# Optimization experiments

Hardware: AMD Instinct MI355X
Metric: run time of the kernel (lower is better)

Reference implementation:

```python
import math
import jax
import jax.numpy as jnp
from jax import lax
import numpy as np

D_MODEL = 1024
BATCH = 8
SEQ = 4096
DEPTH = 2
DEC_BATCH = 4
DEC_SEQ = 4096

N_META = 16
NORM_EPS = 1e-6
N_BRANCH = 4
BRANCH_WIDTH = D_MODEL // 2
D_FF = 4 * D_MODEL

HG_WIDTH = BRANCH_WIDTH
HG_HEAD_DIM = 128
HG_HEADS = HG_WIDTH // HG_HEAD_DIM
HG_CHUNK = 64
LB_FLOOR = 1e-20

SC_WIDTH = BRANCH_WIDTH
SC_KSIZE = 3

DA_HEADS = 4
DA_QK_DIM = 64
DA_V_DIM = 2 * DA_QK_DIM
DA_QK_WIDTH = DA_HEADS * 2 * DA_QK_DIM
DA_WIDTH = DA_HEADS * DA_V_DIM
ROPE_THETA = 500000.0
ROPE_DIM = DA_QK_DIM // 4
Q_BLOCK = 128
SUBLN_EPS = 1e-5

RW_WIDTH = BRANCH_WIDTH
RW_HEAD_DIM = 64
RW_HEADS = RW_WIDTH // RW_HEAD_DIM
RW_DECAY_RANK = 64
RW_ICLR_RANK = 64
RW_GATE_RANK = 128
RW_LNX_EPS = 64e-5
RW_SIZES = (RW_WIDTH, RW_WIDTH, RW_WIDTH, RW_DECAY_RANK, RW_DECAY_RANK, RW_ICLR_RANK, RW_ICLR_RANK, RW_GATE_RANK)
RW_COLS = sum(RW_SIZES)
IN_SIZES = (HG_WIDTH,) * 5 + (SC_WIDTH,) * 3 + (DA_QK_WIDTH, DA_QK_WIDTH, DA_WIDTH, RW_COLS)
N_IN = sum(IN_SIZES)


def _split(z, sizes):
    return jnp.split(z, [int(c) for c in np.cumsum(sizes)[:-1]], axis=-1)


def rms_norm(x, g, eps=NORM_EPS):
    xf = x.astype(jnp.float32)
    y = xf * lax.rsqrt(jnp.mean(xf * xf, axis=-1, keepdims=True) + eps)
    return (y * g.astype(jnp.float32)).astype(x.dtype)


def rope_partial(x, pos):
    half = ROPE_DIM // 2
    inv = ROPE_THETA ** (-jnp.arange(half, dtype=jnp.float32) / half)
    ang = pos[:, None] * inv[None, :]
    cos, sin = jnp.cos(ang), jnp.sin(ang)
    x1 = x[..., :half].astype(jnp.float32)
    x2 = x[..., half:ROPE_DIM].astype(jnp.float32)
    rot = jnp.concatenate([x1 * cos - x2 * sin, x2 * cos + x1 * sin], axis=-1).astype(x.dtype)
    return jnp.concatenate([rot, x[..., ROPE_DIM:]], axis=-1)


def centred_shift(u):
    up = jnp.pad(u, ((0, 0), (1, 1), (0, 0)))
    return 0.5 * (up[:, :-2] + up[:, 2:])


def gla_chunk_scan(q, k, logf, v):
    B, H, T, DK = q.shape
    DV = v.shape[-1]
    n = T // HG_CHUNK

    def to_chunks(a):
        return jnp.moveaxis(a.reshape(B, H, n, HG_CHUNK, a.shape[-1]), 2, 0)

    causal = jnp.tril(jnp.ones((HG_CHUNK, HG_CHUNK), dtype=bool))[:, :, None]

    def step(S, inp):
        qi, ki, gi, vi = inp
        b = jnp.cumsum(gi, axis=2)
        diff = b[:, :, :, None, :] - b[:, :, None, :, :]
        decay = jnp.where(causal, jnp.exp(jnp.where(causal, diff, 0.0)), 0.0)
        attn = jnp.einsum('bhtk,bhtsk,bhsk->bhts', qi, decay, ki)
        o = (jnp.einsum('bhts,bhsv->bhtv', attn, vi)
             + jnp.einsum('bhtk,bhkv->bhtv', qi * jnp.exp(b), S))
        b_last = b[:, :, -1:, :]
        S = (jnp.exp(b_last[:, :, 0, :, None]) * S
             + jnp.einsum('bhsk,bhsv->bhkv', ki * jnp.exp(b_last - b), vi))
        return S, o

    S0 = jnp.zeros((B, H, DK, DV), jnp.float32)
    _, o = lax.scan(step, S0, (to_chunks(q), to_chunks(k), to_chunks(logf), to_chunks(v)))
    return jnp.moveaxis(o, 0, 2).reshape(B, H, T, DV)


def hgrn2_mixer(q, f_fwd, f_bwd, i, g, lb, onorm_g):
    dt = q.dtype
    B, L, _ = q.shape
    pad = (-N_META) % HG_CHUNK

    def heads(t):
        t = jnp.pad(t.astype(jnp.float32), ((0, 0), (pad, 0), (0, 0)))
        return t.reshape(B, L + pad, HG_HEADS, HG_HEAD_DIM).transpose(0, 2, 1, 3)

    qh, vh = heads(q), heads(i)
    outs = []
    for d, f_raw in enumerate((f_fwd, f_bwd)):
        lb_d = lb[d].astype(jnp.float32)
        logf = jnp.logaddexp(jnp.log(jnp.maximum(lb_d, LB_FLOOR)),
                             jnp.log1p(-lb_d) + jax.nn.log_sigmoid(f_raw.astype(jnp.float32)))
        seqs = (qh, heads(-jnp.expm1(logf)), heads(logf), vh)
        if d == 1:
            seqs = tuple(jnp.flip(t, axis=2) for t in seqs)
        o = gla_chunk_scan(*seqs)
        if d == 1:
            o = jnp.flip(o, axis=2)
        outs.append(o)
    o = (outs[0] + outs[1]).transpose(0, 2, 1, 3)[:, pad:]
    o = rms_norm(o, onorm_g.reshape(HG_HEADS, HG_HEAD_DIM)).reshape(B, L, HG_WIDTH)
    return (o * jax.nn.silu(g.astype(jnp.float32))).astype(dt)


def shortconv_mixer(b, c, h, conv_w):
    L = h.shape[1]
    half = SC_KSIZE // 2
    u = jnp.pad(c * h, ((0, 0), (half, half), (0, 0)))
    y = u[:, 0:L] * conv_w[0]
    for j in range(1, SC_KSIZE):
        y = y + u[:, j:j + L] * conv_w[j]
    return (b * y).astype(h.dtype)


def diff_attention_mixer(q, k, v, qn_g, kn_g, lam_p, subln_g, lam_init, pos):
    dt = v.dtype
    B, L, _ = q.shape
    q = q.reshape(B, L, DA_HEADS, 2, DA_QK_DIM).transpose(0, 2, 3, 1, 4)
    k = k.reshape(B, L, DA_HEADS, 2, DA_QK_DIM).transpose(0, 2, 3, 1, 4)
    v = v.reshape(B, L, DA_HEADS, DA_V_DIM).transpose(0, 2, 1, 3)
    q = rope_partial(rms_norm(q, qn_g), pos) * (DA_QK_DIM ** -0.5)
    k = rope_partial(rms_norm(k, kn_g), pos)
    lam_p = lam_p.astype(jnp.float32)
    lam = jnp.exp(jnp.sum(lam_p[0] * lam_p[1])) - jnp.exp(jnp.sum(lam_p[2] * lam_p[3])) + lam_init
    n_blk = -(-L // Q_BLOCK)
    qp = jnp.pad(q, ((0, 0), (0, 0), (0, 0), (0, n_blk * Q_BLOCK - L), (0, 0)))
    qb = jnp.moveaxis(qp.reshape(B, DA_HEADS, 2, n_blk, Q_BLOCK, DA_QK_DIM), 3, 0)

    def block(qi):
        s = jnp.einsum('bhmqd,bhmkd->bhmqk', qi, k).astype(jnp.float32)
        p = jax.nn.softmax(s, axis=-1)
        w = p[:, :, 0] - lam * p[:, :, 1]
        return jnp.einsum('bhqk,bhkv->bhqv', w.astype(dt), v)

    o = lax.map(block, qb)
    o = jnp.moveaxis(o, 0, 2).reshape(B, DA_HEADS, n_blk * Q_BLOCK, DA_V_DIM)[:, :, :L]
    o = rms_norm(o, subln_g, SUBLN_EPS) * (1.0 - lam_init)
    return o.transpose(0, 2, 1, 3).reshape(B, L, DA_WIDTH).astype(dt)


def rwkv7_scan(r, w, k, v, kk, a):
    B, L, H, N = r.shape

    def step(S, inp):
        rt, wt, kt, vt, kkt, at = inp
        sa = jnp.einsum('bhvk,bhk->bhv', S, -kkt)
        S = (S * wt[:, :, None, :] + sa[..., None] * (kkt * at)[:, :, None, :]
             + vt[..., None] * kt[:, :, None, :])
        return S, jnp.einsum('bhvk,bhk->bhv', S, rt)

    xs = tuple(jnp.moveaxis(t, 1, 0) for t in (r, w, k, v, kk, a))
    _, o = lax.scan(step, jnp.zeros((B, H, N, N), jnp.float32), xs)
    return jnp.moveaxis(o, 0, 1)


def rwkv7_mixer(cols, mu, w0, w2, a0, a2, g2, k_k, k_a, r_k, lnx_g, lnx_b):
    dt = cols.dtype
    B, L, _ = cols.shape
    u = cols.astype(jnp.float32)
    xm = u + mu * (centred_shift(u) - u)
    r, k, v, wl_f, wl_b, al_f, al_b, gl = _split(xm, RW_SIZES)

    def heads(t):
        return t.reshape(B, L, RW_HEADS, RW_HEAD_DIM)

    kk = heads(k * k_k)
    kk = kk / jnp.maximum(jnp.sqrt(jnp.sum(kk * kk, axis=-1, keepdims=True)), 1e-12)
    rh, vh = heads(r), heads(v)
    outs, keys = [], []
    for d, (wl, al) in enumerate(((wl_f, al_f), (wl_b, al_b))):
        wlog = -jax.nn.softplus(-(w0[d] + jnp.tanh(wl) @ w2[d])) - 0.5
        decay = heads(jnp.exp(-jnp.exp(wlog)))
        a = jax.nn.sigmoid(a0[d] + al @ a2[d])
        kd = heads(k * (1.0 + (a - 1.0) * k_a))
        seqs = (rh, decay, kd, vh, kk, heads(a))
        if d == 1:
            seqs = tuple(jnp.flip(t, axis=1) for t in seqs)
        o = rwkv7_scan(*seqs)
        if d == 1:
            o = jnp.flip(o, axis=1)
        outs.append(o)
        keys.append(kd)
    o = outs[0] + outs[1]
    mean = jnp.mean(o, axis=-1, keepdims=True)
    var = jnp.mean(jnp.square(o - mean), axis=-1, keepdims=True)
    o = ((o - mean) * lax.rsqrt(var + RW_LNX_EPS)).reshape(B, L, RW_WIDTH) * lnx_g + lnx_b
    bonus = jnp.sum(rh * (keys[0] + keys[1]) * r_k, axis=-1, keepdims=True) * vh
    y = (o + bonus.reshape(B, L, RW_WIDTH)) * (jax.nn.sigmoid(gl) @ g2)
    return y.astype(dt)


def encoder_layer(x, l, p, lb, pos):
    B, L, _ = x.shape
    h = rms_norm(x, p['norm_mix_g'][l])
    z = h @ p['w_in'][l]
    hq, hf_f, hf_b, hi, hg, sb, sc, sh, dq, dk, dv, rw = _split(z, IN_SIZES)
    y_hg = hgrn2_mixer(hq, hf_f, hf_b, hi, hg, lb, p['hgrn_onorm_g'][l])
    y_sc = shortconv_mixer(sb, sc, sh, p['conv_w'][l])
    y_da = diff_attention_mixer(dq, dk, dv, p['diff_qnorm_g'][l], p['diff_knorm_g'][l],
                                p['diff_lambda'][l], p['diff_subln_g'][l],
                                0.8 - 0.6 * math.exp(-0.3 * l), pos)
    y_rw = rwkv7_mixer(rw, p['rwkv_mu'][l], p['rwkv_w0'][l], p['rwkv_w2'][l], p['rwkv_a0'][l],
                       p['rwkv_a2'][l], p['rwkv_g2'][l], p['rwkv_k_k'][l], p['rwkv_k_a'][l],
                       p['rwkv_r_k'][l], p['rwkv_lnx_g'][l], p['rwkv_lnx_b'][l])
    gates = jax.nn.sigmoid(h @ p['w_gate'][l]).reshape(B, L, N_BRANCH, D_MODEL)
    merged = gates[:, :, 0] * (y_hg @ p['branch_proj'][l, 0])
    for n, y_n in enumerate((y_sc, y_da, y_rw), start=1):
        merged = merged + gates[:, :, n] * (y_n @ p['branch_proj'][l, n])
    x = x + merged @ p['w_out'][l]
    h2 = rms_norm(x, p['norm_mlp_g'][l])
    x = x + jnp.square(jax.nn.relu(h2 @ p['mlp_w1'][l])) @ p['mlp_w2'][l]
    return x


def trunk(x, p):
    B, S, _ = x.shape
    meta = jnp.broadcast_to(p['meta_tokens'].astype(x.dtype)[None], (B, N_META, D_MODEL))
    h = jnp.concatenate([meta, x], axis=1)
    pos = jnp.arange(N_META + S, dtype=jnp.float32)
    sm = jax.nn.softmax(p['hgrn_lb_logits'].astype(jnp.float32), axis=1)
    lb = jnp.cumsum(sm, axis=1) - sm[:, :1]
    for l in range(DEPTH):
        h = encoder_layer(h, l, p, lb[:, l], pos)
    return h[:, N_META:]


def setup_inputs(seed: int = 0) -> dict:
    key = jax.random.key(seed)
    keys = jax.random.split(key, 40)
# ... rest of the reference not shown
```

## Files before the change

### kernel.hip

```cpp
#include <hip/hip_runtime.h>
#include <hip/hip_cooperative_groups.h>
#include <cstdio>
#include <cstdint>
namespace cg = cooperative_groups;
#define PROBE 0
#define DEV __device__ __forceinline__
__device__ __forceinline__ int lsd(int x) { asm volatile("" : "+s"(x)); return x; }
__device__ __forceinline__ int launder_tid(int wv) { int l; asm volatile("v_mbcnt_lo_u32_b32 %0, -1, 0\n\tv_mbcnt_hi_u32_b32 %0, -1, %0" : "=v"(l)); return wv * 64 + l; }
namespace pg8 {
#define PG8_LAS __attribute__((address_space(3)))
typedef unsigned short bf16_t;
typedef short bf16x8 __attribute__((ext_vector_type(8)));
typedef float f32x4 __attribute__((ext_vector_type(4)));
typedef unsigned u32x4 __attribute__((ext_vector_type(4)));
constexpr int BM = 256, BK = 64, HALF = 128, HTB = HALF * BK * 2  , STAGE_BYTES = 8 * HTB, NXCD = 8, WGM = 8;

__host__ __device__ __forceinline__ int lds_byte(int r, int c) { const int st = (r >> 4) * 2 + (c >> 5), rr = r & 15, cc = c & 31, ob = rr * 64 + cc * 2; return st * 1024 + (ob ^ (((ob >> 9) & 1) << 5)); }
__host__ __device__ __forceinline__ void stage_rc(int b, int& R, int& C) { const int st = b / 1024, sb = b % 1024, swz = sb ^ (((sb >> 9) & 1) << 5); R = (st >> 1) * 16 + swz / 64; C = (st & 1) * 32 + (swz % 64) / 2; }
__host__ __device__ __forceinline__ int perm32(int rho) { const int n = rho >> 4, i = rho & 15; return 8 * (i >> 2) + 4 * n + (i & 3); }

struct Unit { int pm, pn; };
struct Gemm { const bf16_t* A; const bf16_t* Bt; int M, N, K; int pn_per_ab; size_t ab_stride; };

struct StaticOrder {
// ... 655 lines not shown
            __syncthreads();
#pragma unroll
            for (int k4 = 0; k4 < 4; ++k4) { const bf16x8 a = *(const bf16x8*)(Qs + (tt * 16 + l15) * 136 + k4 * 32 + quad * 8);
#pragma unroll
                for (int v4 = 0; v4 < 4; ++v4) { const bf16x8 b = *(const bf16x8*)(Sb + ((vt0 + v4) * 16 + l15) * 136 + k4 * 32 + quad * 8); accO[v4] = mfma16(a, b, accO[v4]); } }
            __syncthreads();
        }
#pragma unroll
        for (int s2 = 0; s2 < 2; ++s2)
#pragma unroll
            for (int jj = 0; jj < 4; ++jj) Am[(tt * 16 + quad * 4 + jj) * 72 + (st0 + s2) * 16 + l15] = (bf16_t)(pk2(accA[s2][jj], 0.f) & 0xffffu);
        __syncthreads();
#pragma unroll
        for (int ks = 0; ks < 2; ++ks) { const bf16x8 a = *(const bf16x8*)(Am + (tt * 16 + l15) * 72 + ks * 32 + quad * 8);
#pragma unroll
            for (int v4 = 0; v4 < 4; ++v4) { const bf16x8 b = *(const bf16x8*)(VT + ((vt0 + v4) * 16 + l15) * 72 + ks * 32 + quad * 8); accO[v4] = mfma16(a, b, accO[v4]); } }
#pragma unroll
        for (int v4 = 0; v4 < 4; ++v4)
#pragma unroll
            for (int jj = 0; jj < 4; ++jj) Ost[(tt * 16 + quad * 4 + jj) * 132 + (vt0 + v4) * 16 + l15] = accO[v4][jj];
        __syncthreads();
        {   float o[16], ss = 0.f;
#pragma unroll
            for (int e = 0; e < 16; ++e) { o[e] = Ost[j * 132 + c0 + e]; ss += o[e] * o[e]; }
            ss = red8(ss);
            const float rs = rsqrtf(ss * (1.f / 128.f) + 1e-6f);
            float gf[16]; unpack8(gv[0], gf); unpack8(gv[1], gf + 8);
#pragma unroll
            for (int e = 0; e < 16; ++e) { const float gg = gf[e]; o[e] = o[e] * rs * P.in[I_ONORM][layer * 512 + head * 128 + c0 + e] * (gg / (1.f + __expf(-gg))); }
            if (valid) { uint4* yp = (uint4*)(slotp(P, 2) + (size_t)r * 512 + head * 128 + c0); yp[0] = pack8(o); yp[1] = pack8(o + 8); }
        }
        __syncthreads();
    }
}
DEV void phase_vtrans(const Params& P0, unsigned char* lds, int bid, int nb, int wv) {
    Params P = load_params(); asm volatile("" : "+s"(P.ws));
    bf16_t* T = (bf16_t*)lds;
    const bf16_t* V = slotp(P, 12); bf16_t* VTg = slotp(P, 6);
    const int tid = launder_tid(wv);
    for (int unit = bid; unit < 4 * 65 * 8; unit += nb) {
        const int sl = unit / 520, rem = unit - sl * 520, pt = rem >> 3, vdt = rem & 7;
        { const int tok = tid >> 3, c8 = (tid & 7) * 8, p = pt * 64 + tok;
          uint4 v = make_uint4(0, 0, 0, 0);
          if (p < LSEQ) v = *(const uint4*)(V + (size_t)row_of(sl, p) * 512 + vdt * 64 + c8);
          *(uint4*)(T + tok * 72 + c8) = v; }
        __syncthreads();
        { const int vd = tid >> 3, t8 = (tid & 7) * 8;
          unsigned short e[8];
#pragma unroll
          for (int i = 0; i < 8; ++i) { const int pp = t8 + i; const int sp = (pp & ~12) | (((pp >> 2) & 1) << 3) | (((pp >> 3) & 1) << 2); e[i] = T[sp * 72 + vd]; }
          uint4 o; o.x = e[0] | ((unsigned)e[1] << 16); o.y = e[2] | ((unsigned)e[3] << 16); o.z = e[4] | ((unsigned)e[5] << 16); o.w = e[6] | ((unsigned)e[7] << 16);
          *(uint4*)(VTg + (size_t)(sl * 512 + vdt * 64 + vd) * 4160 + pt * 64 + t8) = o; }
        __syncthreads();
    }
}
DEV int crow(int r, int hi) { return (r & 3) + 8 * (r >> 2) + 4 * hi; }
typedef unsigned u32x4_t __attribute__((ext_vector_type(4)));
struct AttnStage { u32x4_t k0, k1, v0, v1; };
DEV void attn_stage_load(const Params& P, int sl, int head, int kt, int tid, AttnStage& st) {
    const bf16_t* Kg = slotp(P, 11); const bf16_t* VTg = slotp(P, 6);
    { const int ci = tid, krow = ci >> 4, kc = ci & 15; const int p = kt * 64 + krow; const int r = p < LSEQ ? row_of(sl, p) : 0; st.k0 = GLD16(Kg + (size_t)r * 512 + head * 128 + kc * 8); }
    { const int ci = tid + 512, krow = ci >> 4, kc = ci & 15; const int p = kt * 64 + krow; const int r = p < LSEQ ? row_of(sl, p) : 0; st.k1 = GLD16(Kg + (size_t)r * 512 + head * 128 + kc * 8); }
    { const int vi = tid, vrow = vi >> 3, vc = vi & 7; st.v0 = GLD16(VTg + (size_t)(sl * 512 + head * 128 + vrow) * 4160 + kt * 64 + vc * 8); }
    { const int vi = tid + 512, vrow = vi >> 3, vc = vi & 7; st.v1 = GLD16(VTg + (size_t)(sl * 512 + head * 128 + vrow) * 4160 + kt * 64 + vc * 8); }
}
DEV void attn_stage_store(unsigned char* buf, int tid, const AttnStage& st) {
    bf16_t* Kt = (bf16_t*)buf; bf16_t* Vt = (bf16_t*)(buf + 17408);
    { const int ci = tid, krow = ci >> 4, kc = ci & 15; *(u32x4_t*)(Kt + krow * 136 + kc * 8) = st.k0; }
    { const int ci = tid + 512, krow = ci >> 4, kc = ci & 15; *(u32x4_t*)(Kt + krow * 136 + kc * 8) = st.k1; }
    { const int vi = tid, vrow = vi >> 3, vc = vi & 7; *(u32x4_t*)(Vt + vrow * 72 + vc * 8) = st.v0; }
    { const int vi = tid + 512, vrow = vi >> 3, vc = vi & 7; *(u32x4_t*)(Vt + vrow * 72 + vc * 8) = st.v1; }
}
DEV void phase_attn(const Params& P0, int layer, unsigned char* lds, int ua, int ub, int uc, int wv) {
    Params P = load_params(); asm volatile("" : "+s"(P.ws));
    const int tid = launder_tid(wv), lane = tid & 63, w = __builtin_amdgcn_readfirstlane(tid >> 6), map = w >> 2, qsub = w & 3, qi = lane & 31, hi = lane >> 5;
    const float lam_init = layer == 0 ? 0.2f : 0.35550906759096934f;
    float lam;
    { const float* lp = P.in[I_LAM] + (size_t)layer * 256; float s1 = 0.f, s2 = 0.f;
      for (int i = 0; i < 64; ++i) { s1 += lp[i] * lp[64 + i]; s2 += lp[128 + i] * lp[192 + i]; }
      lam = __expf(s1) - __expf(s2) + lam_init; }
    float* Ex = (float*)lds;
#pragma unroll 1
    for (int ui = 0; ui < 3; ++ui) {
        const int unit = ui == 0 ? ua : (ui == 1 ? ub : uc);
        if (unit < 0) continue;
        const int sh = unit < 512 ? (unit >> 5) : unit - 512, qb = unit < 512 ? (unit & 31) : 32, sl = sh >> 2, head = sh & 3;
        const int qrow0 = qb < 32 ? sl * 4096 + qb * 128 : TREAL + sl * 16; const int nvalid = qb < 32 ? 128 : 16;
        bf16x8 Qf[4];
        { const bf16_t* qp = slotp(P, 10) + (size_t)(qrow0 + qsub * 32 + qi) * 512 + head * 128 + map * 64 + hi * 8;
#pragma unroll
          for (int ds = 0; ds < 4; ++ds) Qf[ds] = __builtin_bit_cast(bf16x8, GLD16(qp + ds * 16)); }
        AttnStage st;
        attn_stage_load(P, sl, head, 0, tid, st); attn_stage_store(lds, tid, st); attn_stage_load(P, sl, head, 1, tid, st);
        __syncthreads();
        f32x16 O[4];
#pragma unroll
        for (int v = 0; v < 4; ++v)
#pragma unroll
            for (int r = 0; r < 16; ++r) O[v][r] = 0.f;
        float m_run = -INFINITY, l_run = 0.f;
#pragma unroll 1
        for (int kt = 0; kt < 65; ++kt) {
            if (kt + 1 < 65) attn_stage_store(lds + ((kt + 1) & 1) * 35840, tid, st);
            if (kt + 2 < 65) attn_stage_load(P, sl, head, kt + 2, tid, st);
            const unsigned char* buf = lds + (kt & 1) * 35840;
            const bf16_t* Kb = (const bf16_t*)buf; const bf16_t* Vb = (const bf16_t*)(buf + 17408);
            f32x16 S0, S1;
#pragma unroll
            for (int r = 0; r < 16; ++r) { S0[r] = 0.f; S1[r] = 0.f; }
#pragma unroll
            for (int ds = 0; ds < 4; ++ds) {
                const bf16x8 a0 = *(const bf16x8*)(Kb + qi * 136 + map * 64 + ds * 16 + hi * 8);
                const bf16x8 a1 = *(const bf16x8*)(Kb + (32 + qi) * 136 + map * 64 + ds * 16 + hi * 8);
                S0 = mfma32(a0, Qf[ds], S0); S1 = mfma32(a1, Qf[ds], S1); }
            if (kt == 64) {
#pragma unroll
                for (int r = 0; r < 16; ++r) { if (crow(r, hi) >= 16) S0[r] = -INFINITY; S1[r] = -INFINITY; } }
            float mx = -INFINITY;
#pragma unroll
            for (int r = 0; r < 16; ++r) mx = fmaxf(mx, fmaxf(S0[r], S1[r]));
            { const auto sw = __builtin_amdgcn_permlane32_swap(__float_as_uint(mx), __float_as_uint(mx), false, false); mx = fmaxf(__uint_as_float(sw[0]), __uint_as_float(sw[1])); }
            const float m_new = fmaxf(m_run, mx); const float alpha = __builtin_amdgcn_exp2f(m_run - m_new); m_run = m_new;
            float ps = 0.f;
#pragma unroll
            for (int r = 0; r < 16; ++r) { S0[r] = __builtin_amdgcn_exp2f(S0[r] - m_new); S1[r] = __builtin_amdgcn_exp2f(S1[r] - m_new); ps += S0[r] + S1[r]; }
            l_run = l_run * alpha + ps;
            if (__builtin_amdgcn_ballot_w64(alpha != 1.0f) != 0ull) {
#pragma unroll
                for (int v = 0; v < 4; ++v)
#pragma unroll
                    for (int r = 0; r < 16; ++r) O[v][r] *= alpha; }
            bf16x8 pf[2][2];
#pragma unroll
            for (int half = 0; half < 2; ++half) {
                uint4 a, b;
                a.x = pk2(S0[half * 8 + 0], S0[half * 8 + 1]); a.y = pk2(S0[half * 8 + 2], S0[half * 8 + 3]); a.z = pk2(S0[half * 8 + 4], S0[half * 8 + 5]); a.w = pk2(S0[half * 8 + 6], S0[half * 8 + 7]);
                b.x = pk2(S1[half * 8 + 0], S1[half * 8 + 1]); b.y = pk2(S1[half * 8 + 2], S1[half * 8 + 3]); b.z = pk2(S1[half * 8 + 4], S1[half * 8 + 5]); b.w = pk2(S1[half * 8 + 6], S1[half * 8 + 7]);
                pf[0][half] = __builtin_bit_cast(bf16x8, a); pf[1][half] = __builtin_bit_cast(bf16x8, b); }
#pragma unroll
            for (int v = 0; v < 4; ++v)
#pragma unroll
                for (int sub = 0; sub < 2; ++sub)
#pragma unroll
                    for (int half = 0; half < 2; ++half) {
                        const bf16x8 av = *(const bf16x8*)(Vb + (v * 32 + qi) * 72 + sub * 32 + half * 16 + hi * 8);
                        O[v] = mfma32(av, pf[sub][half], O[v]); }
            __syncthreads();
        }
        const float l_tot = l_run + __shfl_xor(l_run, 32); const float inv = 1.0f / l_tot;
        if (map == 1) {
#pragma unroll
            for (int v = 0; v < 4; ++v)
#pragma unroll
                for (int r = 0; r < 16; ++r) Ex[(qsub * 32 + qi) * 132 + v * 32 + crow(r, hi)] = O[v][r] * inv; }
        __syncthreads();
        if (map == 0) {
            float ss = 0.f;
#pragma unroll
            for (int v = 0; v < 4; ++v)
#pragma unroll
                for (int r = 0; r < 16; ++r) { const float o = O[v][r] * inv - lam * Ex[(qsub * 32 + qi) * 132 + v * 32 + crow(r, hi)]; O[v][r] = o; ss += o * o; }
            ss += __shfl_xor(ss, 32);
            const float rs = rsqrtf(ss * (1.f / 128.f) + 1e-5f) * (1.f - lam_init);
            if (qsub * 32 + qi < nvalid) {
                bf16_t* yp = slotp(P, 4) + (size_t)(qrow0 + qsub * 32 + qi) * 512 + head * 128;
#pragma unroll
                for (int v = 0; v < 4; ++v)
#pragma unroll
                    for (int rg = 0; rg < 4; ++rg) { const int vd0 = v * 32 + 8 * rg + 4 * hi; const f32x4 gg = *(const f32x4*)(P.in[I_SUBLN] + layer * 128 + vd0);
                        uint2 o; o.x = pk2(O[v][rg * 4 + 0] * rs * gg[0], O[v][rg * 4 + 1] * rs * gg[1]); o.y = pk2(O[v][rg * 4 + 2] * rs * gg[2], O[v][rg * 4 + 3] * rs * gg[3]);
                        *(uint2*)(yp + vd0) = o; } }
        }
        __syncthreads();
    }
}
DEV float dpp_f(float x, const int ctrl) { return x; }
template <int CTRL> DEV float dppmov(float x) { return __builtin_bit_cast(float, __builtin_amdgcn_update_dpp(0, __builtin_bit_cast(int, x), CTRL, 0xf, 0xf, true)); }
DEV float sum16(float x) { x += dppmov<0xB1>(x); x += dppmov<0x4E>(x); x += dppmov<0x141>(x); x += dppmov<0x140>(x); return x; }
constexpr int RW_CH = 16, RW_BUF_F = 5120 + 256 + 4096, RW_BUFB = RW_BUF_F * 4;
struct RwRegs { u32x4_t r, k, kk, e, a, v; };
DEV void unpack8v(const u32x4_t w, float* f) { unpack8(make_uint4(w.x, w.y, w.z, w.w), f); }
DEV void rw_stage_load(const Params& P, RwRegs& g, int sl, int head, int dir, int qr, int ck, int t) {
    if (t < 128) { const int step = t >> 3, ch8 = (t & 7) * 8, sidx = ck * RW_CH + step;
        if (sidx < LSEQ) { const int p = dir ? LSEQ - 1 - sidx : sidx; const size_t ro = (size_t)row_of(sl, p) * 512 + head * 64 + ch8;
            g.r = *(const u32x4_t*)(slotp(P, 17) + ro); g.k = *(const u32x4_t*)(slotp(P, 18) + ro); g.kk = *(const u32x4_t*)(slotp(P, 20) + ro);
            g.e = *(const u32x4_t*)(slotp(P, 22 + dir) + ro); g.a = *(const u32x4_t*)(slotp(P, dir == 0 ? 24 : 13) + ro); } }
    if (t < 32) { const int tt = t, s2 = tt >> 1, r8 = (tt & 1) * 8, si2 = ck * RW_CH + s2;
        if (si2 < LSEQ) { const int p2 = dir ? LSEQ - 1 - si2 : si2; g.v = *(const u32x4_t*)(slotp(P, 19) + (size_t)row_of(sl, p2) * 512 + head * 64 + qr * 16 + r8); } }
}
DEV void rw_stage_write(const Params& P, int layer, unsigned char* buf, const RwRegs& g, int head, int ck, int t) {
    float* Rr = (float*)buf; float* Ww = Rr + 1024; float* Kd = Ww + 1024; float* Kk = Kd + 1024; float* Bb = Kk + 1024; float* Vs = Bb + 1024;
    if (t < 128) { const int step = t >> 3, ch8 = (t & 7) * 8, sidx = ck * RW_CH + step;
        if (sidx < LSEQ) {
            float r[8], k[8], kk[8], e[8], a[8];
            unpack8v(g.r, r); unpack8v(g.k, k); unpack8v(g.kk, kk); unpack8v(g.e, e); unpack8v(g.a, a);
            float ww[8], kd[8], bb[8];
#pragma unroll
            for (int j = 0; j < 8; ++j) { ww[j] = __expf(-e[j]); kd[j] = k[j] * (1.f + (a[j] - 1.f) * P.in[I_KA][layer * 512 + head * 64 + ch8 + j]); bb[j] = kk[j] * a[j]; }
            const int o = step * 64 + ch8;
            *(f32x4*)(Rr + o) = (f32x4){r[0], r[1], r[2], r[3]}; *(f32x4*)(Rr + o + 4) = (f32x4){r[4], r[5], r[6], r[7]};
            *(f32x4*)(Ww + o) = (f32x4){ww[0], ww[1], ww[2], ww[3]}; *(f32x4*)(Ww + o + 4) = (f32x4){ww[4], ww[5], ww[6], ww[7]};
            *(f32x4*)(Kd + o) = (f32x4){kd[0], kd[1], kd[2], kd[3]}; *(f32x4*)(Kd + o + 4) = (f32x4){kd[4], kd[5], kd[6], kd[7]};
            *(f32x4*)(Kk + o) = (f32x4){kk[0], kk[1], kk[2], kk[3]}; *(f32x4*)(Kk + o + 4) = (f32x4){kk[4], kk[5], kk[6], kk[7]};
            *(f32x4*)(Bb + o) = (f32x4){bb[0], bb[1], bb[2], bb[3]}; *(f32x4*)(Bb + o + 4) = (f32x4){bb[4], bb[5], bb[6], bb[7]};
        } }
    if (t < 32) { const int tt = t, s2 = tt >> 1, r8 = (tt & 1) * 8, si2 = ck * RW_CH + s2;
        if (si2 < LSEQ) { float v[8]; unpack8v(g.v, v);
            *(f32x4*)(Vs + s2 * 16 + r8) = (f32x4){v[0], v[1], v[2], v[3]}; *(f32x4*)(Vs + s2 * 16 + r8 + 4) = (f32x4){v[4], v[5], v[6], v[7]}; } }
}
DEV void rw_flush(const Params& P, const unsigned char* buf, int sl, int head, int dir, int qr, int ck, int t) {
    if (t >= 160 && t < 192) { const float* Op = (const float*)buf + 5376; const int tt = t - 160, s2 = tt >> 1, r8 = (tt & 1) * 8, sidx = ck * RW_CH + s2;
        if (sidx < LSEQ) { const int p = dir ? LSEQ - 1 - sidx : sidx; float o[8];
#pragma unroll
            for (int j = 0; j < 8; ++j) { const int row = r8 + j; const f32x4* q = (const f32x4*)(Op + s2 * 256 + (row >> 2) * 64 + (row & 3) * 16);
                const f32x4 a = q[0], b = q[1], c = q[2], d = q[3];
                o[j] = ((a[0] + a[1]) + (a[2] + a[3])) + ((b[0] + b[1]) + (b[2] + b[3])) + (((c[0] + c[1]) + (c[2] + c[3])) + ((d[0] + d[1]) + (d[2] + d[3]))); }
            *(uint4*)(slotp(P, 15 + dir) + (size_t)row_of(sl, p) * 512 + head * 64 + qr * 16 + r8) = pack8(o); } }
}
DEV void phase_rw_scan(const Params& P0, int layer, unsigned char* lds, int bid, int nb, int wv) {
    Params P = load_params(); asm volatile("" : "+s"(P.ws));
    const int tid = launder_tid(wv), lane = tid & 63, w = __builtin_amdgcn_readfirstlane(tid >> 6), li = lane & 15, rl = (w & 3) * 4 + (lane >> 4);
    constexpr int NCK = (LSEQ + RW_CH - 1) / RW_CH;
    typedef float f32x2 __attribute__((ext_vector_type(2)));
    for (int unit = bid; unit < 256; unit += nb) {
        const int sl = unit >> 6, head = (unit >> 3) & 7, dir = (unit >> 2) & 1, qr = unit & 3;
        f32x2 SA = (f32x2){0.f, 0.f}, SB = (f32x2){0.f, 0.f};
        RwRegs g; g.r = g.k = g.kk = g.e = g.a = g.v = (u32x4_t){0u, 0u, 0u, 0u};
        if (w >= 4) { rw_stage_load(P, g, sl, head, dir, qr, 0, tid - 256); rw_stage_write(P, layer, lds, g, head, 0, tid - 256); rw_stage_load(P, g, sl, head, dir, qr, 1, tid - 256); }
        __syncthreads();
#pragma unroll 1
        for (int ck = 0; ck < NCK; ++ck) {
            unsigned char* buf = lds + (ck & 1) * RW_BUFB;
            if (w >= 4) {
                if (ck + 1 < NCK) rw_stage_write(P, layer, lds + ((ck + 1) & 1) * RW_BUFB, g, head, ck + 1, tid - 256);
                if (ck + 2 < NCK) rw_stage_load(P, g, sl, head, dir, qr, ck + 2, tid - 256);
                if (ck > 0) rw_flush(P, lds + ((ck - 1) & 1) * RW_BUFB, sl, head, dir, qr, ck - 1, tid - 256);
            } else {
                const float* Rr = (const float*)buf + li * 4; const float* Vs = (const float*)buf + 5120 + rl; float* Op = (float*)buf + 5376 + w * 64 + lane;
                const int ns = (LSEQ - ck * RW_CH) < RW_CH ? (LSEQ - ck * RW_CH) : RW_CH;
                f32x4 rr = *(const f32x4*)(Rr), ww = *(const f32x4*)(Rr + 1024), kd = *(const f32x4*)(Rr + 2048), kk = *(const f32x4*)(Rr + 3072), bb = *(const f32x4*)(Rr + 4096); float vv = Vs[0];
#pragma unroll 2
                for (int i = 0; i < ns; ++i) {
                    const int in = i < RW_CH - 1 ? i + 1 : RW_CH - 1;
                    const f32x4 rr_n = *(const f32x4*)(Rr + in * 64), ww_n = *(const f32x4*)(Rr + 1024 + in * 64), kd_n = *(const f32x4*)(Rr + 2048 + in * 64);
                    const f32x4 kk_n = *(const f32x4*)(Rr + 3072 + in * 64), bb_n = *(const f32x4*)(Rr + 4096 + in * 64); const float vv_n = Vs[in * 16];
                    f32x2 p = SA * (f32x2){kk[0], kk[1]}; p = __builtin_elementwise_fma(SB, (f32x2){kk[2], kk[3]}, p);
                    const f32x2 vv2 = (f32x2){vv, vv};
// ... 132 lines not shown
            float nb_[16];
#pragma unroll
            for (int t = 0; t < 16; ++t) nb_[t] = -bt[t] * gC;
            uint4* BP = (uint4*)(rec + 4096) + lane * 2; BP[0] = pack8(nb_); BP[1] = pack8(nb_ + 8);
            uint4* PP = (uint4*)(rec + 6144) + lane * 2; PP[0] = pack8(ps); PP[1] = pack8(ps + 8);
            ((float*)(rec + 8704))[lane] = gC;
        }
        asm volatile("s_waitcnt lgkmcnt(0)" ::: "memory");
    }
}
struct RwcRegs { u32x4_t a, b, c, v; };
DEV void rwc_load(const Params& P, RwcRegs& g, int sh, int dir, int ck, int t) {
    const unsigned char* rec = rwc_rec(P, dir, sh * RWC_NCK + ck);
    g.a = GLD16(rec + (size_t)t * 16); g.b = GLD16(rec + (size_t)(t + 256) * 16);
    if (t < 48) g.c = GLD16(rec + (size_t)(t + 512) * 16);
    if (t < 128) { const int j = t >> 3, r8 = (t & 7) * 8, sidx = ck * 16 + j; const int sc = sidx < LSEQ ? sidx : LSEQ - 1; const int p = dir ? LSEQ - 1 - sc : sc;
        g.v = GLD16(slotp(P, 19) + (size_t)row_of(sh >> 3, p) * 512 + (sh & 7) * 64 + r8); if (sidx >= LSEQ) g.v = (u32x4_t){0u, 0u, 0u, 0u}; }
}
DEV void rwc_store(unsigned char* buf, const RwcRegs& g, int t) {
    *(u32x4_t*)(buf + t * 16) = g.a; *(u32x4_t*)(buf + (t + 256) * 16) = g.b;
    if (t < 48) *(u32x4_t*)(buf + (t + 512) * 16) = g.c;
    if (t < 128) { bf16_t* VsT = (bf16_t*)(buf + RWC_REC); const int j = t >> 3, r8 = (t & 7) * 8;
        VsT[(r8 + 0) * 16 + j] = (bf16_t)(g.v.x & 0xffffu); VsT[(r8 + 1) * 16 + j] = (bf16_t)(g.v.x >> 16); VsT[(r8 + 2) * 16 + j] = (bf16_t)(g.v.y & 0xffffu); VsT[(r8 + 3) * 16 + j] = (bf16_t)(g.v.y >> 16);
        VsT[(r8 + 4) * 16 + j] = (bf16_t)(g.v.z & 0xffffu); VsT[(r8 + 5) * 16 + j] = (bf16_t)(g.v.z >> 16); VsT[(r8 + 6) * 16 + j] = (bf16_t)(g.v.w & 0xffffu); VsT[(r8 + 7) * 16 + j] = (bf16_t)(g.v.w >> 16); }
}
DEV void phase_rwc_scan(const Params& P0, unsigned char* lds, int bid, int nb, int wv) {
    Params P = load_params(); asm volatile("" : "+s"(P.ws));
    const int tid = launder_tid(wv), lane = tid & 63, w = __builtin_amdgcn_readfirstlane(tid >> 6), l15 = lane & 15, quad = lane >> 4;
    constexpr int BUFB = RWC_REC + 2048;
    for (int u2 = bid; u2 < 64; u2 += nb) {
        const int sh = u2 & 31, dir = u2 >> 5; const int sl = sh >> 3, head = sh & 7;
        f32x4 ST[4];
#pragma unroll
        for (int ct = 0; ct < 4; ++ct) ST[ct] = (f32x4){0.f, 0.f, 0.f, 0.f};
        RwcRegs g; g.a = g.b = g.c = g.v = (u32x4_t){0u, 0u, 0u, 0u};
        if (w >= 4) { rwc_load(P, g, sh, dir, 0, tid - 256); rwc_store(lds, g, tid - 256); rwc_load(P, g, sh, dir, 1, tid - 256); }
        __syncthreads();
#pragma unroll 1
        for (int ck = 0; ck < RWC_NCK; ++ck) {
            const unsigned char* buf = lds + (ck & 1) * BUFB;
            if (w >= 4) {
                if (ck + 1 < RWC_NCK) rwc_store(lds + ((ck + 1) & 1) * BUFB, g, tid - 256);
                if (ck + 2 < RWC_NCK) rwc_load(P, g, sh, dir, ck + 2, tid - 256);
            } else {
                const bf16_t* AP = (const bf16_t*)buf; const bf16_t* RP = AP + 1024; const bf16_t* BP = (const bf16_t*)(buf + 4096); const bf16_t* PP = (const bf16_t*)(buf + 6144);
                const bf16_t* QP = (const bf16_t*)(buf + 8192); const float* GC = (const float*)(buf + 8704); const bf16_t* VsT = (const bf16_t*)(buf + RWC_REC);
                const u32x4_t z4 = (u32x4_t){0u, 0u, 0u, 0u};
                u32x4_t sb0, sb1;
                sb0.x = pk2(ST[0][0], ST[0][1]); sb0.y = pk2(ST[0][2], ST[0][3]); sb0.z = pk2(ST[1][0], ST[1][1]); sb0.w = pk2(ST[1][2], ST[1][3]);
                sb1.x = pk2(ST[2][0], ST[2][1]); sb1.y = pk2(ST[2][2], ST[2][3]); sb1.z = pk2(ST[3][0], ST[3][1]); sb1.w = pk2(ST[3][2], ST[3][3]);
                const bf16x8 SB0 = __builtin_bit_cast(bf16x8, sb0), SB1 = __builtin_bit_cast(bf16x8, sb1);
                const bf16x8 a0 = *(const bf16x8*)(AP + l15 * 64 + (0 * 4 + quad) * 8), a1 = *(const bf16x8*)(AP + l15 * 64 + (1 * 4 + quad) * 8);
                const bf16x8 r0 = *(const bf16x8*)(RP + l15 * 64 + (0 * 4 + quad) * 8), r1 = *(const bf16x8*)(RP + l15 * 64 + (1 * 4 + quad) * 8);
                const u32x4_t vq = quad < 2 ? *(const u32x4_t*)(VsT + (w * 16 + l15) * 16 + quad * 8) : z4;
                const u32x4_t qq = quad < 2 ? *(const u32x4_t*)(QP + l15 * 16 + quad * 8) : z4;
                f32x4 gcv[4]; uint2 bqv[4]; u32x4_t pqv[4];
#pragma unroll
                for (int ct = 0; ct < 4; ++ct) { gcv[ct] = *(const f32x4*)(GC + ct * 16 + quad * 4); bqv[ct] = *(const uint2*)(BP + (ct * 16 + l15) * 16 + quad * 4);
                    pqv[ct] = quad < 2 ? *(const u32x4_t*)(PP + (ct * 16 + l15) * 16 + quad * 8) : z4; }
                const bf16x8 VB = __builtin_bit_cast(bf16x8, vq), QA = __builtin_bit_cast(bf16x8, qq);
                f32x4 Wt = (f32x4){0.f, 0.f, 0.f, 0.f}, Ot = Wt;
                Wt = mfma16(a0, SB0, Wt); Wt = mfma16(a1, SB1, Wt);
                Ot = mfma16(r0, SB0, Ot); Ot = mfma16(r1, SB1, Ot); Ot = mfma16(QA, VB, Ot);
                u32x4_t wb; wb.x = pk2(Wt[0], Wt[1]); wb.y = pk2(Wt[2], Wt[3]); wb.z = 0u; wb.w = 0u;
                const bf16x8 WB = __builtin_bit_cast(bf16x8, wb);
#pragma unroll
                for (int ct = 0; ct < 4; ++ct) {
                    u32x4_t ba; ba.x = bqv[ct].x; ba.y = bqv[ct].y; ba.z = 0u; ba.w = 0u;
                    f32x4 acc = ST[ct] * gcv[ct];
                    acc = mfma16(__builtin_bit_cast(bf16x8, ba), WB, acc);
                    acc = mfma16(__builtin_bit_cast(bf16x8, pqv[ct]), VB, acc);
                    ST[ct] = acc;
                }
                bf16_t* Oo = slotp(P, 15 + dir);
#pragma unroll
                for (int jj = 0; jj < 4; ++jj) { const int sidx = ck * 16 + quad * 4 + jj;
                    if (sidx < LSEQ) { const int p = dir ? LSEQ - 1 - sidx : sidx; ((__attribute__((address_space(1))) bf16_t*)Oo)[(size_t)row_of(sl, p) * 512 + head * 64 + w * 16 + l15] = (bf16_t)(pk2(Ot[jj], 0.f) & 0xffffu); } }
            }
            __syncthreads();
        }
    }
}

#define LAS __attribute__((address_space(3)))
#define XB_TMO      128
#define XB_XCNT(j)  (256  + 64 * (j))
#define XB_XSUB(j)  (1280 + 64 * (j))
#define XB_XGEN(j)  (2304 + 64 * (j))
#define XB_TOP      3328
#define XB_TOPGEN   3392
#define XCD_BAR_WORDS 3456
#define XB_SPIN_CAP (1u << 18)

__device__ __forceinline__ unsigned xb_ld(unsigned* p)              { return __hip_atomic_load(p, __ATOMIC_RELAXED, __HIP_MEMORY_SCOPE_AGENT); }
__device__ __forceinline__ unsigned xb_add(unsigned* p, unsigned v) { return __hip_atomic_fetch_add(p, v, __ATOMIC_RELAXED, __HIP_MEMORY_SCOPE_AGENT); }
__device__ __forceinline__ unsigned xb_xcc_id() { return (unsigned)__builtin_amdgcn_s_getreg((3 << 11) | 20) & 0xFu; }
#define XB_SPIN(cond, bar) do { unsigned _sp = 0; while (cond) { __builtin_amdgcn_s_sleep(1); \
    if ((++_sp & 255u) == 0u) { if (xb_ld(&(bar)[XB_TMO])) break; if (_sp > XB_SPIN_CAP) { atomicAdd(&(bar)[XB_TMO], 1u); break; } } } } while (0)

struct XcdBarrier {
    unsigned* bar; unsigned x;
    volatile LAS unsigned* st;
};

__device__ __forceinline__ XcdBarrier xcd_barrier_post(unsigned* bar, volatile LAS unsigned* st, int wv) {
    XcdBarrier b; b.bar = bar; b.x = xb_xcc_id(); b.st = st;
    if (launder_tid(wv) == 0) (void)xb_add(&bar[XB_XCNT(b.x)], 1u);
    return b;
}
__device__ __forceinline__ void xcd_barrier_complete(unsigned* bar, unsigned x, unsigned& nloc, unsigned& nx) {
    const unsigned G = gridDim.x * gridDim.y * gridDim.z;
    unsigned sum, cnt, mine, sp = 0u;
    for (;;) {
        sum = 0u; cnt = 0u; mine = 0u;
#pragma unroll
        for (unsigned j = 0; j < 16; ++j) { const unsigned c = xb_ld(&bar[XB_XCNT(j)]); sum += c; cnt += (c > 0u) ? 1u : 0u; mine = (j == x) ? c : mine; }
        if (sum == G) break;
        __builtin_amdgcn_s_sleep(1);
        if ((++sp & 255u) == 0u) { if (xb_ld(&bar[XB_TMO])) break; if (sp > XB_SPIN_CAP) { atomicAdd(&bar[XB_TMO], 1u); break; } }
    }
    nloc = mine > 0u ? mine : 1u; nx = cnt > 0u ? cnt : 1u;
}

__device__ __forceinline__ void xcd_barrier(const XcdBarrier& b, int wv) {
    asm volatile("s_waitcnt vmcnt(0)" ::: "memory");
    __syncthreads();
    if (launder_tid(wv) == 0) {
        unsigned* bar = b.bar;
        __builtin_amdgcn_s_waitcnt(0);
        unsigned nloc = b.st[0], nx = b.st[1];
        if (nloc == 0u) { xcd_barrier_complete(bar, b.x, nloc, nx); b.st[0] = nloc; b.st[1] = nx; }
        const unsigned old = xb_add(&bar[XB_XSUB(b.x)], 1u);
        const unsigned gen = old / nloc;
        if (old + 1u == (gen + 1u) * nloc) {
            __builtin_amdgcn_fence(__ATOMIC_RELEASE, "agent");
            asm volatile("s_waitcnt vmcnt(0)" ::: "memory");
            const unsigned og = xb_add(&bar[XB_TOP], 1u);
            const unsigned tg = og / nx;
            if (og + 1u == (tg + 1u) * nx) xb_add(&bar[XB_TOPGEN], 1u);
            else XB_SPIN(xb_ld(&bar[XB_TOPGEN]) == tg, bar);
            __builtin_amdgcn_fence(__ATOMIC_ACQUIRE, "agent");
            xb_add(&bar[XB_XGEN(b.x)], 1u);
            asm volatile("s_waitcnt vmcnt(0)" ::: "memory");
        } else {
            XB_SPIN(xb_ld(&bar[XB_XGEN(b.x)]) == gen, bar);
            __builtin_amdgcn_fence(__ATOMIC_ACQUIRE, "agent");
            asm volatile("s_waitcnt vmcnt(0)" ::: "memory");
        }
    }
    __syncthreads();
}

__global__ void __launch_bounds__(512) mega_fwd(Params P) {
    extern __shared__ __attribute__((aligned(16))) unsigned char lds[];
    cg::grid_group grid = cg::this_grid();
    const int bid = blockIdx.x, nb = gridDim.x; const int wv = __builtin_amdgcn_readfirstlane(threadIdx.x >> 6);
    volatile LAS unsigned* MISC = (volatile LAS unsigned*)((LAS unsigned char*)lds + 131072 + 256);
    if (threadIdx.x < 4) MISC[threadIdx.x] = 0u;
    __syncthreads();
    XcdBarrier xbar;
    { Params Pb = load_params(); xbar = xcd_barrier_post((unsigned*)Pb.ws, MISC, wv); }
#define GSYNC() xcd_barrier(xbar, wv)
    PG8_LAS unsigned char* ldsl = (PG8_LAS unsigned char*)lds;
#pragma unroll 1
    for (int layer_ = 0; layer_ < 2; ++layer_) {
        phase_weights(P, lsd(layer_), lds, bid, nb, wv);
        grid.sync();
#pragma unroll 1
        for (int g_ = 0; g_ < NGRP; ++g_) {
            #define Mpost ((lsd(layer_) == 0 && lsd(g_) == 2) ? TGP : TREAL)
#define NVALID ((lsd(layer_) == 0 && lsd(g_) == 2) ? TG + 128 : TG)
            phase_rmsnorm(P, lsd(g_), lsd(layer_) == 0, I_NMIX, lsd(layer_), TGP, NVALID, bid, nb, wv);
            if (PROBE == 5) { phase_rmsnorm(P, lsd(g_), lsd(layer_) == 0, I_NMIX, lsd(layer_), TGP, NVALID, bid, nb, wv); }
            GSYNC();
            if (PROBE == 6) { for (int q_ = 0; q_ < 15; ++q_) GSYNC(); }
            for (int rep_ = 0; rep_ < (PROBE == 3 ? 2 : 1); ++rep_)
            { Params Pl = load_params(); asm volatile("" : "+s"(Pl.ws)); pg8::bf16_t* W = (pg8::bf16_t*)(Pl.ws + WS_W); pg8::Gemm gm{slotp(Pl, 0), W + WO_IN, TGP, 7680, 1024, 0, 0}; pg8::StaticOrder S; S.init(TGP, 7680, nb, bid);
              pg8::EpiBf<0> E{slotp(Pl, 2), 512, SLOT_E};
              pg8::gemm_phase<pg8::EpiBf<0>, pg8::StaticOrder, true, true>(ldsl, gm, S, E, wv); }
            GSYNC();
            phase_da_prep(P, lsd(layer_), bid, nb, wv);
            phase_hg1(P, lsd(layer_), lds, bid, nb, wv);
            if (PROBE == 4) { phase_hg1(P, lsd(layer_), lds, bid, nb, wv); }
            GSYNC();
            phase_hg2(P, bid, nb, wv);
            GSYNC();
            phase_hg3(P, lsd(layer_), lds, bid, nb, wv);
            GSYNC();
            phase_conv(P, lsd(layer_), bid, nb, wv);
            if (PROBE == 5) { phase_conv(P, lsd(layer_), bid, nb, wv); }
            phase_vtrans(P, lds, bid, nb, wv);
            if (PROBE == 5) { phase_vtrans(P, lds, bid, nb, wv); }
            phase_rw_prep(P, lsd(layer_), bid, nb, wv);
            if (PROBE == 5) { phase_rw_prep(P, lsd(layer_), bid, nb, wv); }
            GSYNC();
            { Params Pl = load_params(); asm volatile("" : "+s"(Pl.ws)); pg8::bf16_t* W = (pg8::bf16_t*)(Pl.ws + WS_W); pg8::Gemm gm{slotp(Pl, 21), W + WO_LR, TGP, 2560, 384, 0, 0}; pg8::StaticOrder S; S.init(TGP, 2560, nb, bid);
              pg8::EpiLR E{slotp(Pl, 22), slotp(Pl, 23), slotp(Pl, 24), slotp(Pl, 13), slotp(Pl, 14), Pl.in[I_W0] + lsd(layer_) * 1024, Pl.in[I_A0] + lsd(layer_) * 1024};
              pg8::gemm_phase<pg8::EpiLR, pg8::StaticOrder, true, true>(ldsl, gm, S, E, wv); }
            GSYNC();
            phase_rwc_pre(P, lsd(layer_), lds, bid, nb, wv);
            GSYNC();
            if (nb == 256) {
                const int nun = lsd(layer_) == 0 ? 528 : 512;
                if (bid < 64) { phase_rwc_scan(P, lds, bid, nb, wv); __syncthreads(); phase_attn(P, lsd(layer_), lds, bid, -1, -1, wv); }
                else { const int bq = bid - 64; phase_attn(P, lsd(layer_), lds, 64 + bq, 256 + bq, (448 + bq < nun) ? 448 + bq : -1, wv); }
            } else {
                phase_rwc_scan(P, lds, bid, nb, wv); __syncthreads();
                for (int u = bid; u < (lsd(layer_) == 0 ? 528 : 512); u += nb) phase_attn(P, lsd(layer_), lds, u, -1, -1, wv);
            }
            GSYNC();
            phase_rw_post(P, lsd(layer_), lsd(g_), lsd(layer_) == 0 ? TG : TREAL, bid, nb, wv);
            if (PROBE == 5) { phase_rw_post(P, lsd(layer_), lsd(g_), lsd(layer_) == 0 ? TG : TREAL, bid, nb, wv); }
            GSYNC();
            { Params Pl = load_params(); asm volatile("" : "+s"(Pl.ws)); pg8::bf16_t* W = (pg8::bf16_t*)(Pl.ws + WS_W); pg8::Gemm gm{slotp(Pl, 2), W + WO_BP, Mpost, 4096, 512, 4, SLOT_B}; pg8::StaticOrder S; S.init(Mpost, 4096, nb, bid);
              pg8::EpiBf<0> E{slotp(Pl, 6), 4096, 0};
              pg8::gemm_phase<pg8::EpiBf<0>, pg8::StaticOrder, true, true>(ldsl, gm, S, E, wv); }
            GSYNC();
            { Params Pl = load_params(); asm volatile("" : "+s"(Pl.ws)); pg8::bf16_t* W = (pg8::bf16_t*)(Pl.ws + WS_W); pg8::Gemm gm{slotp(Pl, 0), W + WO_G, Mpost, 4096, 1024, 0, 0}; pg8::StaticOrder S; S.init(Mpost, 4096, nb, bid);
              pg8::EpiGate E{slotp(Pl, 6), slotp(Pl, 14)};
              pg8::gemm_phase<pg8::EpiGate, pg8::StaticOrder, true, true>(ldsl, gm, S, E, wv); }
            GSYNC();
            { Params Pl = load_params(); asm volatile("" : "+s"(Pl.ws)); pg8::bf16_t* W = (pg8::bf16_t*)(Pl.ws + WS_W); pg8::Gemm gm{slotp(Pl, 14), W + WO_OUT, Mpost, 1024, 1024, 0, 0}; pg8::StaticOrder S; S.init(Mpost, 1024, nb, bid);
              pg8::EpiResid E{lsd(layer_) == 0 ? x_in_row(Pl, lsd(g_), 0) : (const float*)x_cur_row(Pl, lsd(g_), 0), lsd(layer_) == 0 ? Pl.in[I_META] : (const float*)nullptr, x_cur_row(Pl, lsd(g_), 0), GPTR(float, Pl.ws + WS_XMETA), lsd(g_), NVALID};
              pg8::gemm_phase<pg8::EpiResid, pg8::StaticOrder, true, true>(ldsl, gm, S, E, wv); }
            GSYNC();
            phase_rmsnorm(P, lsd(g_), false, I_NMLP, lsd(layer_), Mpost, NVALID, bid, nb, wv);
            if (PROBE == 5) { phase_rmsnorm(P, lsd(g_), false, I_NMLP, lsd(layer_), Mpost, NVALID, bid, nb, wv); }
            GSYNC();
            for (int rep_ = 0; rep_ < (PROBE == 7 ? 2 : 1); ++rep_)
            { Params Pl = load_params(); asm volatile("" : "+s"(Pl.ws)); pg8::bf16_t* W = (pg8::bf16_t*)(Pl.ws + WS_W); pg8::Gemm gm{slotp(Pl, 0), W + WO_1, Mpost, 4096, 1024, 0, 0}; pg8::StaticOrder S; S.init(Mpost, 4096, nb, bid);
              pg8::EpiBf<1> E{slotp(Pl, 6), 4096, 0};
              pg8::gemm_phase<pg8::EpiBf<1>, pg8::StaticOrder, true, true>(ldsl, gm, S, E, wv); }
            GSYNC();
            { Params Pl = load_params(); asm volatile("" : "+s"(Pl.ws)); pg8::bf16_t* W = (pg8::bf16_t*)(Pl.ws + WS_W); pg8::Gemm gm{slotp(Pl, 6), W + WO_2, Mpost, 1024, 4096, 0, 0}; pg8::StaticOrder S; S.init(Mpost, 1024, nb, bid);
              pg8::EpiResid E{(const float*)x_cur_row(Pl, lsd(g_), 0), (const float*)nullptr, x_cur_row(Pl, lsd(g_), 0), GPTR(float, Pl.ws + WS_XMETA), lsd(g_), NVALID};
              pg8::gemm_phase<pg8::EpiResid, pg8::StaticOrder, true, true>(ldsl, gm, S, E, wv); }
            GSYNC();
        }
    }
}

extern "C" void kernel_launch(void* const* d_in, const int* in_sizes, int n_in, void* d_out, int out_size, void* d_ws, size_t ws_size, hipStream_t stream) {
    static int grid = 0;
    if (grid == 0) {
        if (n_in != 29 || ws_size < WS_NEED) { fprintf(stderr, "kernel_launch: need 29 inputs and %zu bytes of workspace; got %d, %zu\n", (size_t)WS_NEED, n_in, ws_size); grid = -1; return; }
        int dev = 0, cus = 0, per_cu = 0;
        if (hipGetDevice(&dev) != hipSuccess || hipDeviceGetAttribute(&cus, hipDeviceAttributeMultiprocessorCount, dev) != hipSuccess) { grid = -1; return; }
        if (hipFuncSetAttribute((const void*)mega_fwd, hipFuncAttributeMaxDynamicSharedMemorySize, LDS_BYTES) != hipSuccess) { fprintf(stderr, "kernel_launch: hipFuncSetAttribute failed\n"); grid = -1; return; }
        if (hipOccupancyMaxActiveBlocksPerMultiprocessor(&per_cu, (const void*)mega_fwd, 512, LDS_BYTES) != hipSuccess || per_cu < 1) { fprintf(stderr, "kernel_launch: occupancy query says %d\n", per_cu); per_cu = 1; }
        (void)hipGetLastError();
        grid = cus;
    }
    if (grid < 0) return;
    if (hipMemsetAsync(d_ws, 0, 16384, stream) != hipSuccess) { fprintf(stderr, "kernel_launch: memset failed\n"); return; }
    Params p{};
    for (int i = 0; i < 29; ++i) p.in[i] = (const float*)d_in[i];
    p.out = (float*)d_out; p.ws = (unsigned char*)d_ws;
    void* args[] = {&p};
    hipError_t e = hipLaunchCooperativeKernel((const void*)mega_fwd, dim3(grid), dim3(512), args, LDS_BYTES, stream);
    if (e != hipSuccess) fprintf(stderr, "kernel_launch: cooperative launch failed: %s (grid %d)\n", hipGetErrorString(e), grid);
}
```

Measured before the change: 11.09 ms.

## Split tail attention units across KV halves with a flash-decoding combine pass

Sixty-four of the attention query-block units are split in two along the key/value tiles and handed to 128 blocks as their third unit. Each half writes unnormalized partial outputs plus running max and sum to a scratch slot, and a new combine phase merges them after the grid sync, then applies the differential subtraction and sub-layer norm. The goal is to even out per-block work in the attention phase, where a subset of blocks previously ran three full units. The cost is extra scratch traffic, a combine pass, and reuse of slot 22 as partial storage, which must not conflict with its other uses.

```diff
diff --git a/kernel.hip b/kernel.hip
--- a/kernel.hip
+++ b/kernel.hip
@@ -761,16 +761,19 @@
     float* Ex = (float*)lds;
 #pragma unroll 1
     for (int ui = 0; ui < 3; ++ui) {
-        const int unit = ui == 0 ? ua : (ui == 1 ? ub : uc);
+        int unit = ui == 0 ? ua : (ui == 1 ? ub : uc);
         if (unit < 0) continue;
+        const int ucode = unit; unit = ucode & 4095; const int hmode = ucode >> 12;
         const int sh = unit < 512 ? (unit >> 5) : unit - 512, qb = unit < 512 ? (unit & 31) : 32, sl = sh >> 2, head = sh & 3;
         const int qrow0 = qb < 32 ? sl * 4096 + qb * 128 : TREAL + sl * 16; const int nvalid = qb < 32 ? 128 : 16;
+        const bool active = (qsub * 32 < nvalid) && (hmode == 0 || hmode >= 3 || (qsub >> 1) == hmode - 1);
         bf16x8 Qf[4];
         { const bf16_t* qp = slotp(P, 10) + (size_t)(qrow0 + qsub * 32 + qi) * 512 + head * 128 + map * 64 + hi * 8;
 #pragma unroll
           for (int ds = 0; ds < 4; ++ds) Qf[ds] = __builtin_bit_cast(bf16x8, GLD16(qp + ds * 16)); }
         AttnStage st;
-        attn_stage_load(P, sl, head, 0, tid, st); attn_stage_store(lds, tid, st); attn_stage_load(P, sl, head, 1, tid, st);
+        const int kt0 = hmode == 4 ? 33 : 0, kt1 = hmode == 3 ? 33 : 65;
+        attn_stage_load(P, sl, head, kt0, tid, st); attn_stage_store(lds + (kt0 & 1) * 35840, tid, st); attn_stage_load(P, sl, head, kt0 + 1, tid, st);
         __syncthreads();
         f32x16 O[4];
 #pragma unroll
@@ -779,11 +782,12 @@
             for (int r = 0; r < 16; ++r) O[v][r] = 0.f;
         float m_run = -INFINITY, l_run = 0.f;
 #pragma unroll 1
-        for (int kt = 0; kt < 65; ++kt) {
-            if (kt + 1 < 65) attn_stage_store(lds + ((kt + 1) & 1) * 35840, tid, st);
-            if (kt + 2 < 65) attn_stage_load(P, sl, head, kt + 2, tid, st);
+        for (int kt = kt0; kt < kt1; ++kt) {
+            if (kt + 1 < kt1) attn_stage_store(lds + ((kt + 1) & 1) * 35840, tid, st);
+            if (kt + 2 < kt1) attn_stage_load(P, sl, head, kt + 2, tid, st);
             const unsigned char* buf = lds + (kt & 1) * 35840;
             const bf16_t* Kb = (const bf16_t*)buf; const bf16_t* Vb = (const bf16_t*)(buf + 17408);
+            if (active) {
             f32x16 S0, S1;
 #pragma unroll
             for (int r = 0; r < 16; ++r) { S0[r] = 0.f; S1[r] = 0.f; }
@@ -824,9 +828,19 @@
                     for (int half = 0; half < 2; ++half) {
                         const bf16x8 av = *(const bf16x8*)(Vb + (v * 32 + qi) * 72 + sub * 32 + half * 16 + hi * 8);
                         O[v] = mfma32(av, pf[sub][half], O[v]); }
+            }
             __syncthreads();
         }
         const float l_tot = l_run + __shfl_xor(l_run, 32); const float inv = 1.0f / l_tot;
+        if (hmode >= 3) {
+            float* pt = (float*)slotp(P, 22) + ((size_t)(((unit - 448) * 2 + (hmode - 3)) * 2 + map) * 128 + qsub * 32 + qi) * 130;
+#pragma unroll
+            for (int v = 0; v < 4; ++v)
+#pragma unroll
+                for (int rg = 0; rg < 4; ++rg) { float* d = pt + v * 32 + 8 * rg + 4 * hi; d[0] = O[v][rg * 4 + 0]; d[1] = O[v][rg * 4 + 1]; d[2] = O[v][rg * 4 + 2]; d[3] = O[v][rg * 4 + 3]; }
+            if (hi == 0) { pt[128] = m_run; pt[129] = l_tot; }
+            __syncthreads();
+            continue; }
         if (map == 1) {
 #pragma unroll
             for (int v = 0; v < 4; ++v)
@@ -841,7 +855,7 @@
                 for (int r = 0; r < 16; ++r) { const float o = O[v][r] * inv - lam * Ex[(qsub * 32 + qi) * 132 + v * 32 + crow(r, hi)]; O[v][r] = o; ss += o * o; }
             ss += __shfl_xor(ss, 32);
             const float rs = rsqrtf(ss * (1.f / 128.f) + 1e-5f) * (1.f - lam_init);
-            if (qsub * 32 + qi < nvalid) {
+            if (active && qsub * 32 + qi < nvalid) {
                 bf16_t* yp = slotp(P, 4) + (size_t)(qrow0 + qsub * 32 + qi) * 512 + head * 128;
 #pragma unroll
                 for (int v = 0; v < 4; ++v)
@@ -1140,6 +1154,31 @@
     }
 }
 
+
+DEV void phase_attn_combine(const Params& P0, int layer, int bid, int nb, int wv) {
+    Params P = load_params(); asm volatile("" : "+s"(P.ws));
+    ROWPRO
+    const float lam_init = layer == 0 ? 0.2f : 0.35550906759096934f;
+    float lam;
+    { const float* lp = P.in[I_LAM] + (size_t)layer * 256; const float s1 = wave_sum(lp[lane] * lp[64 + lane]), s2 = wave_sum(lp[128 + lane] * lp[192 + lane]); lam = __expf(s1) - __expf(s2) + lam_init; }
+    const float* PT = (const float*)slotp(P, 22);
+    for (int task = gw; task < 64 * 128; task += ngw) {
+        const int ul = task >> 7, row = task & 127, unit = 448 + ul, sh = unit >> 5, qb = unit & 31, sl = sh >> 2, head = sh & 3;
+        float om[2][2];
+#pragma unroll
+        for (int map = 0; map < 2; ++map) {
+            const float* pa = PT + ((size_t)((ul * 2 + 0) * 2 + map) * 128 + row) * 130; const float* pb = PT + ((size_t)((ul * 2 + 1) * 2 + map) * 128 + row) * 130;
+            const float ma = pa[128], la = pa[129], mb = pb[128], lb = pb[129];
+            const float M = fmaxf(ma, mb), fa = __builtin_amdgcn_exp2f(ma - M), fb = __builtin_amdgcn_exp2f(mb - M);
+            const float inv = 1.0f / (la * fa + lb * fb);
+            om[map][0] = (pa[lane * 2] * fa + pb[lane * 2] * fb) * inv; om[map][1] = (pa[lane * 2 + 1] * fa + pb[lane * 2 + 1] * fb) * inv; }
+        const float o0 = om[0][0] - lam * om[1][0], o1 = om[0][1] - lam * om[1][1];
+        const float ss = wave_sum(o0 * o0 + o1 * o1);
+        const float rs = rsqrtf(ss * (1.f / 128.f) + 1e-5f) * (1.f - lam_init);
+        const float g0 = P.in[I_SUBLN][layer * 128 + lane * 2], g1 = P.in[I_SUBLN][layer * 128 + lane * 2 + 1];
+        *(unsigned*)(slotp(P, 4) + (size_t)(sl * 4096 + qb * 128 + row) * 512 + head * 128 + lane * 2) = pk2(o0 * rs * g0, o1 * rs * g1);
+    }
+}
 #define LAS __attribute__((address_space(3)))
 #define XB_TMO      128
 #define XB_XCNT(j)  (256  + 64 * (j))
@@ -1261,12 +1300,15 @@
             if (nb == 256) {
                 const int nun = lsd(layer_) == 0 ? 528 : 512;
                 if (bid < 64) { phase_rwc_scan(P, lds, bid, nb, wv); __syncthreads(); phase_attn(P, lsd(layer_), lds, bid, -1, -1, wv); }
-                else { const int bq = bid - 64; phase_attn(P, lsd(layer_), lds, 64 + bq, 256 + bq, (448 + bq < nun) ? 448 + bq : -1, wv); }
+                else { const int bq = bid - 64;
+                    const int third = bq < 128 ? ((448 + (bq >> 1)) | ((3 + (bq & 1)) << 12)) : ((384 + bq < nun) ? 384 + bq : -1);
+                    phase_attn(P, lsd(layer_), lds, 64 + bq, 256 + bq, third, wv); }
             } else {
                 phase_rwc_scan(P, lds, bid, nb, wv); __syncthreads();
                 for (int u = bid; u < (lsd(layer_) == 0 ? 528 : 512); u += nb) phase_attn(P, lsd(layer_), lds, u, -1, -1, wv);
             }
             GSYNC();
+            if (nb == 256) phase_attn_combine(P, lsd(layer_), bid, nb, wv);
             phase_rw_post(P, lsd(layer_), lsd(g_), lsd(layer_) == 0 ? TG : TREAL, bid, nb, wv);
             if (PROBE == 5) { phase_rw_post(P, lsd(layer_), lsd(g_), lsd(layer_) == 0 ? TG : TREAL, bid, nb, wv); }
             GSYNC();
```

Measured after the change: 10.95 ms. No clear change (-1.3%).
